# Kernel optimization log

Hardware: AMD Instinct MI355X
Metric: run time of the kernel (lower is better)

Reference implementation:

```python
"""Hybrid chunk-causal streaming-encoder trunk with parallel head groups (Hymba-style).

Each layer applies:
  x = x + W_out [ DiffAttn(h) || MultiScalePool(h) || ChunkBandAttn(h) ],  h = RMSNorm(x), all from ONE input projection
  x = x + ConvGatedFFN(RMSNorm(x))
and after DEPTH layers a final RMSNorm.
Input  x: (BATCH, SEQ, D_MODEL) float32.  Output: (BATCH, SEQ, D_MODEL).
"""
import math
import jax, jax.numpy as jnp
from jax import lax

D_MODEL = 1024
BATCH = 2
SEQ = 8192
DEPTH = 4

CHUNK = 64
Q_BLOCK = 128
HEAD_DIM = 64
A_HEADS = 4
A_V = 2 * HEAD_DIM
A_WIDTH = A_HEADS * A_V
B_GROUPS = 4
B_GROUP_DIM = 64
B_WIDTH = B_GROUPS * B_GROUP_DIM
POOL_WINDOWS = (2, 4, 8, 16)
C_HEADS = 4
C_WIDTH = C_HEADS * HEAD_DIM
C_LEFT_CHUNKS = 8
C_BAND = (C_LEFT_CHUNKS + 1) * CHUNK
REL_CLIP = 256
MIX_WIDTH = A_WIDTH + B_WIDTH + C_WIDTH
IN_SPLITS = (A_WIDTH, 2 * A_WIDTH, 3 * A_WIDTH, 3 * A_WIDTH + B_WIDTH,
             3 * A_WIDTH + B_WIDTH + C_WIDTH, 3 * A_WIDTH + B_WIDTH + 2 * C_WIDTH)
IN_WIDTH = 3 * A_WIDTH + B_WIDTH + 3 * C_WIDTH
D_FF = 2816
CONV_WIDTH = 3
EPS = 1e-5
NEG = -1e30


def rms_norm(x, g):
    xf = x.astype(jnp.float32)
    y = xf * lax.rsqrt(jnp.mean(xf * xf, axis=-1, keepdims=True) + EPS)
    return (y * g.astype(jnp.float32)).astype(x.dtype)


def diff_attention(q, k, v, lam, subln_g, lam_init):
    bsz, s_len, h = q.shape[:3]
    nb = s_len // Q_BLOCK
    q = q * (HEAD_DIM ** -0.5)
    qb = q.reshape(bsz, nb, Q_BLOCK, h, 2, HEAD_DIM).transpose(1, 0, 2, 3, 4, 5)
    k_chunk = jnp.arange(s_len) // CHUNK

    def block(args):
        q_i, i = args
        s = jnp.einsum('bqhmd,bkhmd->bhmqk', q_i, k).astype(jnp.float32)
        q_chunk = (i * Q_BLOCK + jnp.arange(Q_BLOCK)) // CHUNK
        mask = k_chunk[None, :] <= q_chunk[:, None]
        p = jax.nn.softmax(jnp.where(mask, s, NEG), axis=-1)
        a = p[:, :, 0] - lam * p[:, :, 1]
        return jnp.einsum('bhqk,bkhe->bqhe', a.astype(v.dtype), v)

    o = lax.map(block, (qb, jnp.arange(nb)))
    o = o.transpose(1, 0, 2, 3, 4).reshape(bsz, s_len, h, A_V)
    o = rms_norm(o, subln_g) * (1.0 - lam_init)
    return o.reshape(bsz, s_len, A_WIDTH)


def pool_mixer(u, pool_w, pool_scale):
    bsz, s_len, _ = u.shape
    uf = u.astype(jnp.float32).reshape(bsz, s_len, B_GROUPS, B_GROUP_DIM)
    cs = jnp.cumsum(uf, axis=1)
    t = jnp.arange(1, s_len + 1, dtype=jnp.float32)
    outs = []
    for g, w in enumerate(POOL_WINDOWS):
        c = cs[:, :, g]
        lagged = jnp.pad(c, ((0, 0), (w, 0), (0, 0)))[:, :s_len]
        cnt = jnp.minimum(t, float(w))[None, :, None]
        outs.append((c - lagged) / cnt - uf[:, :, g])
    d = jnp.stack(outs, axis=2)
    y = jnp.einsum('bsgc,gcd->bsgd', d, pool_w.astype(jnp.float32))
    y = y.reshape(bsz, s_len, B_WIDTH) * pool_scale.astype(jnp.float32)
    return y.astype(u.dtype)


def chunk_band_attention(q, k, v, rel_bias):
    bsz, s_len, h, d = q.shape
    nc = s_len // CHUNK
    qc = (q * (d ** -0.5)).reshape(bsz, nc, CHUNK, h, d)
    pad = ((0, 0), (C_LEFT_CHUNKS, 0), (0, 0), (0, 0), (0, 0))
    kp = jnp.pad(k.reshape(bsz, nc, CHUNK, h, d), pad)
    vp = jnp.pad(v.reshape(bsz, nc, CHUNK, h, d), pad)
    kb = jnp.concatenate([kp[:, j:j + nc] for j in range(C_LEFT_CHUNKS + 1)], axis=2)
    vb = jnp.concatenate([vp[:, j:j + nc] for j in range(C_LEFT_CHUNKS + 1)], axis=2)
    s = jnp.einsum('bcqhd,bckhd->bhcqk', qc, kb).astype(jnp.float32)
    slot = jnp.arange(C_BAND)
    rel = jnp.arange(CHUNK)[:, None] - (slot - C_LEFT_CHUNKS * CHUNK)[None, :]
    idx = jnp.clip(rel, -REL_CLIP, REL_CLIP) + REL_CLIP
    bias = rel_bias.astype(jnp.float32)[:, idx]
    valid = (jnp.arange(nc)[:, None] + slot[None, :] // CHUNK - C_LEFT_CHUNKS) >= 0
    s = jnp.where(valid[None, None, :, None, :], s + bias[None, :, None], NEG)
    p = jax.nn.softmax(s, axis=-1)
    o = jnp.einsum('bhcqk,bckhd->bcqhd', p.astype(v.dtype), vb)
    return o.reshape(bsz, s_len, C_WIDTH)


def conv_gated_ffn(h, w_up, conv_w, conv_b, w_down):
    s_len = h.shape[1]
    a, g = jnp.split(h @ w_up, 2, axis=-1)
    ap = jnp.pad(a, ((0, 0), (CONV_WIDTH - 1, 0), (0, 0)))
    a = conv_b + conv_w[0] * ap[:, 0:s_len]
    for j in range(1, CONV_WIDTH):
        a = a + conv_w[j] * ap[:, j:j + s_len]
    return (jax.nn.silu(a) * g) @ w_down


def setup_inputs(seed: int = 0) -> dict:
    key = jax.random.key(seed)
    ks = jax.random.split(key, 20)
    n = jax.random.normal
    f32 = jnp.float32
    return {
        "x": n(ks[0], (BATCH, SEQ, D_MODEL), f32),
        "attn_norm": 1.0 + 0.02 * n(ks[1], (DEPTH, D_MODEL), f32),
        "w_in": n(ks[2], (DEPTH, D_MODEL, IN_WIDTH), f32) * D_MODEL ** -0.5,
        "lam_q1": 0.1 * n(ks[3], (DEPTH, HEAD_DIM), f32),
        "lam_k1": 0.1 * n(ks[4], (DEPTH, HEAD_DIM), f32),
        "lam_q2": 0.1 * n(ks[5], (DEPTH, HEAD_DIM), f32),
        "lam_k2": 0.1 * n(ks[6], (DEPTH, HEAD_DIM), f32),
        "diff_subln": 1.0 + 0.02 * n(ks[7], (DEPTH, A_V), f32),
        "pool_w": n(ks[8], (DEPTH, B_GROUPS, B_GROUP_DIM, B_GROUP_DIM), f32) * B_GROUP_DIM ** -0.5,
        "pool_scale": 1.0 + 0.02 * n(ks[9], (DEPTH, B_WIDTH), f32),
        "rel_bias": 0.1 * n(ks[10], (DEPTH, C_HEADS, 2 * REL_CLIP + 1), f32),
        "w_out": n(ks[11], (DEPTH, MIX_WIDTH, D_MODEL), f32) * MIX_WIDTH ** -0.5,
        "ffn_norm": 1.0 + 0.02 * n(ks[12], (DEPTH, D_MODEL), f32),
        "w_up": n(ks[13], (DEPTH, D_MODEL, 2 * D_FF), f32) * D_MODEL ** -0.5,
        "conv_w": n(ks[14], (DEPTH, CONV_WIDTH, D_FF), f32) * CONV_WIDTH ** -0.5,
        "conv_b": 0.01 * n(ks[15], (DEPTH, D_FF), f32),
        "w_down": n(ks[16], (DEPTH, D_FF, D_MODEL), f32) * D_FF ** -0.5,
        "final_norm": 1.0 + 0.02 * n(ks[17], (D_MODEL,), f32),
    }


def reference(x, attn_norm, w_in, lam_q1, lam_k1, lam_q2, lam_k2, diff_subln, pool_w, pool_scale,
              rel_bias, w_out, ffn_norm, w_up, conv_w, conv_b, w_down, final_norm):
    bsz, s_len, _ = x.shape
    for l in range(DEPTH):
        h = rms_norm(x, attn_norm[l])
        proj = h @ w_in[l]
        qa, ka, va, ub, qc, kc, vc = jnp.split(proj, IN_SPLITS, axis=-1)
        lam_init = 0.8 - 0.6 * math.exp(-0.3 * l)
        lam = (jnp.exp(jnp.sum(lam_q1[l].astype(jnp.float32) * lam_k1[l].astype(jnp.float32)))
               - jnp.exp(jnp.sum(lam_q2[l].astype(jnp.float32) * lam_k2[l].astype(jnp.float32)))
               + lam_init)
        out_a = diff_attention(qa.reshape(bsz, s_len, A_HEADS, 2, HEAD_DIM),
                               ka.reshape(bsz, s_len, A_HEADS, 2, HEAD_DIM),
                               va.reshape(bsz, s_len, A_HEADS, A_V),
                               lam, diff_subln[l], lam_init)
        out_b = pool_mixer(ub, pool_w[l], pool_scale[l])
        out_c = chunk_band_attention(qc.reshape(bsz, s_len, C_HEADS, HEAD_DIM),
                                     kc.reshape(bsz, s_len, C_HEADS, HEAD_DIM),
                                     vc.reshape(bsz, s_len, C_HEADS, HEAD_DIM),
                                     rel_bias[l])
        mix = jnp.concatenate([out_a, out_b, out_c], axis=-1)
        x = x + mix @ w_out[l]
        x = x + conv_gated_ffn(rms_norm(x, ffn_norm[l]), w_up[l], conv_w[l], conv_b[l], w_down[l])
    return rms_norm(x, final_norm)
```

## Files before the change

### kernel.hip

```cpp
#include <hip/hip_runtime.h>
#include <hip/hip_cooperative_groups.h>
#include <cstdint>
#include <cstdio>
#include <cmath>
namespace cg = cooperative_groups;

constexpr int BATCH = 2, SEQ = 8192, DM = 1024, DEPTH = 4, M = BATCH * SEQ;
constexpr int INW = 2560, DFF = 2816, UPW = 2 * DFF;
constexpr float EPS = 1e-5f;
constexpr float LOG2E = 1.4426950408889634f;
constexpr float C2 = 0.125f * LOG2E;
constexpr int COL_KA = 512, COL_VA = 1024, COL_UB = 1536, COL_QC = 1792, COL_KC = 2048, COL_VC = 2304;

typedef unsigned short bf16_t;
typedef unsigned u32x4 __attribute__((ext_vector_type(4)));
typedef unsigned u32x2 __attribute__((ext_vector_type(2)));
typedef float f32x4 __attribute__((ext_vector_type(4)));
typedef float f32x2_t __attribute__((ext_vector_type(2)));
typedef __bf16 bf16x2_t __attribute__((ext_vector_type(2)));

constexpr size_t MiB = 1u << 20;
constexpr size_t WS_ROWSS = 304 * MiB;
constexpr size_t WS_W = 2 * MiB;
constexpr size_t W_LAYER = 23 * MiB + 512 * 1024, W_IN = 0, W_OUT = 5 * MiB, W_UP = 7 * MiB, W_DOWN = 18 * MiB;
// ... 589 lines not shown
    O=__builtin_amdgcn_mfma_f32_32x32x16_bf16(pa1,(bf16x8){LO[1][0],LO[1][1],LO[1][2],LO[1][3],HI[1][0],HI[1][1],HI[1][2],HI[1][3]},O,0,0,0); \
    O=__builtin_amdgcn_mfma_f32_32x32x16_bf16(pa2,(bf16x8){LO[2][0],LO[2][1],LO[2][2],LO[2][3],HI[2][0],HI[2][1],HI[2][2],HI[2][3]},O,0,0,0); \
    O=__builtin_amdgcn_mfma_f32_32x32x16_bf16(pa3,(bf16x8){LO[3][0],LO[3][1],LO[3][2],LO[3][3],HI[3][0],HI[3][1],HI[3][2],HI[3][3]},O,0,0,0); }while(0)
__device__ __forceinline__ void pv128(f32x16*o,lds_cptr vp,s16x4 (&loA)[4],s16x4 (&hiA)[4],bf16x8 pa0,bf16x8 pa1,bf16x8 pa2,bf16x8 pa3){
  s16x4 loB[4],hiB[4];
  PV128_RD(loB,hiB,vp,4096);      SBAR(); PV128_MM(o[0],loA,hiA); SBAR();
  PV128_RD(loA,hiA,vp,8192);      SBAR(); PV128_MM(o[1],loB,hiB); SBAR();
  PV128_RD(loB,hiB,vp,8192+4096); SBAR(); PV128_MM(o[2],loA,hiA); SBAR();
  PV128_MM(o[3],loB,hiB);
}
namespace dfa { constexpr int DK=0, DV=3*8192, DWS=DV+3*16384, DOST=0, BYTES=DWS+2048; }
template<int THR> __device__ __forceinline__ void diff_unit(int b,int qb,const bf16*Q,const bf16*__restrict__ K,const bf16*__restrict__ V,bf16*O,char*shm){
  int tid_=threadIdx.x; asm volatile("":"+v"(tid_)); const int tid=tid_,lane=tid&63,r32=lane&31,hi=lane>>5; const int wid=__builtin_amdgcn_readfirstlane(tid>>6);
  const long rowbase=(long)b*SEQ; const int q0=qb*QB;
  const bf16*Qw=Q+(rowbase+q0+wid*QBLK)*PQ;
  const bf16*Kh=K+rowbase*PQ,*Vh=V+rowbase*PQ;
  const unsigned lds0=(unsigned)(uintptr_t)shm;
  float*wsf=(float*)(shm+dfa::DWS)+wid*64;
  const bf16*ksrc=Kh+(long)lane*PQ+wid*8;
  const bf16*vsrc=Vh+(long)(16*(wid&3)+(lane>>2))*PQ+(wid>>2)*32+(lane&3)*8;
  const unsigned kdst=lds0+dfa::DK+wid*1024, vdst=lds0+dfa::DV+wid*1024;
  #define DFA_DMA(t,sK,sV) do{ glds16(ksrc+(long)(t)*KVBLK*PQ,(unsigned)__builtin_amdgcn_readfirstlane(kdst+(sK))); \
      glds16(vsrc+(long)(t)*KVBLK*PQ,(unsigned)__builtin_amdgcn_readfirstlane(vdst+(sV))); glds16(vsrc+(long)(t)*KVBLK*PQ+64,(unsigned)__builtin_amdgcn_readfirstlane(vdst+(sV)+8192)); }while(0)
  const lds_cptr vp0=(lds_cptr)shm+dfa::DV+((lane>>4)&1)*32+(lane&3)*8+(4*hi+((lane&15)>>2))*64;
  const int NT=(q0+QB)/KVBLK, tlast=NT-4+(wid>>1);
  DFA_DMA(0,0,0); DFA_DMA(1,8192,16384);
  bf16x8 qr[4];
  #pragma unroll
  for(int d0=0;d0<4;++d0)qr[d0]=*reinterpret_cast<const bf16x8*>(&Qw[(long)r32*PQ+d0*16+hi*8]);
  asm volatile("":"+v"(qr[0]),"+v"(qr[1]),"+v"(qr[2]),"+v"(qr[3]));
  float l_reg=0.f; f32x16 o[4]; o[0]=f32x16{}; o[1]=f32x16{}; o[2]=f32x16{}; o[3]=f32x16{}; f32x16 negm=f32x16{};
  int sK=0,sV=0,sK2=2*8192,sV2=2*16384;
  for(int t=0;t<NT;++t){
    if(t+1<NT){WAIT_BAR(3);}else{WAIT_BAR(0);}
    if(t+2<NT){DFA_DMA(t+2,sK2,sV2);}
    if(t<=tlast){
      f32x16 p0,p1; qkt(p0,p1,shm+dfa::DK+sK,qr,negm,r32,hi);
      const lds_cptr vpt=vp0+sV; s16x4 vlo0[4],vhi0[4]; PV128_RD(vlo0,vhi0,vpt,0); SBAR();
      float rm=p0[0];
      #pragma unroll
      for(int r=0;r<16;++r){rm=__builtin_fmaxf(rm,p0[r]);rm=__builtin_fmaxf(rm,p1[r]);}
      { auto rr=__builtin_amdgcn_permlane32_swap(__float_as_uint(rm),__float_as_uint(rm),false,false); rm=__builtin_fmaxf(__uint_as_float(rr[0]),__uint_as_float(rr[1])); }
      if(t==0||__any(rm>(float)THR)){
        const float dl=(t==0)?rm:__builtin_fmaxf(rm,0.f);
        #pragma unroll
        for(int r=0;r<16;++r){p0[r]-=dl;p1[r]-=dl;negm[r]-=dl;}
        if(t!=0){ const float f=__builtin_amdgcn_exp2f(-dl); l_reg*=f; if(hi==0)wsf[r32]=f; asm volatile("s_waitcnt lgkmcnt(0)":::"memory");
          #pragma unroll
          for(int r=0;r<16;++r){const float fr_=wsf[crow(r,hi)]; o[0][r]*=fr_; o[1][r]*=fr_; o[2][r]*=fr_; o[3][r]*=fr_;} }
      }
      float sacc=0.f;
      #pragma unroll
      for(int r=0;r<16;++r){p0[r]=__builtin_amdgcn_exp2f(p0[r]);p1[r]=__builtin_amdgcn_exp2f(p1[r]);sacc+=p0[r]+p1[r];}
      l_reg+=sacc;
      u32x4 pw0,pw1,pw2,pw3;
      pw0=(u32x4){cvtpk_s(p0[0],p0[1]),cvtpk_s(p0[2],p0[3]),cvtpk_s(p0[4],p0[5]),cvtpk_s(p0[6],p0[7])};
      pw1=(u32x4){cvtpk_s(p0[8],p0[9]),cvtpk_s(p0[10],p0[11]),cvtpk_s(p0[12],p0[13]),cvtpk_s(p0[14],p0[15])};
      pw2=(u32x4){cvtpk_s(p1[0],p1[1]),cvtpk_s(p1[2],p1[3]),cvtpk_s(p1[4],p1[5]),cvtpk_s(p1[6],p1[7])};
      pw3=(u32x4){cvtpk_s(p1[8],p1[9]),cvtpk_s(p1[10],p1[11]),cvtpk_s(p1[12],p1[13]),cvtpk_s(p1[14],p1[15])};
      SBAR(); pv128(o,vpt,vlo0,vhi0,__builtin_bit_cast(bf16x8,pw0),__builtin_bit_cast(bf16x8,pw1),__builtin_bit_cast(bf16x8,pw2),__builtin_bit_cast(bf16x8,pw3));
    }
    sK2=sK; sV2=sV; sK=(sK==2*8192)?0:sK+8192; sV=(sV==2*16384)?0:sV+16384;
  }
  asm volatile("s_waitcnt lgkmcnt(0)\n\ts_barrier":::"memory");
  {auto rr=__builtin_amdgcn_permlane32_swap(__float_as_uint(l_reg),__float_as_uint(l_reg),false,false);l_reg=__uint_as_float(rr[0])+__uint_as_float(rr[1]);}
  if(hi==0)wsf[32+r32]=l_reg;asm volatile("s_waitcnt lgkmcnt(0)":::"memory");
  float rli[16];
  #pragma unroll
  for(int r=0;r<16;++r)rli[r]=__builtin_amdgcn_rcpf(wsf[32+crow(r,hi)]);
  bf16*Ow=O+(rowbase+q0+wid*QBLK)*PO;
  { bf16*stg=(bf16*)(shm+dfa::DOST)+wid*4096;
    #pragma unroll
    for(int r=0;r<16;++r){const int orow=crow(r,hi);
      #pragma unroll
      for(int d0=0;d0<4;++d0)stg[orow*128+d0*32+r32]=__float2bfloat16(o[d0][r]*rli[r]);}
    asm volatile("s_waitcnt lgkmcnt(0)":::"memory");
    #pragma unroll
    for(int i=0;i<8;++i){const int idx=i*64+lane,row=idx>>4,ch=idx&15; const u32x4 v=*(const u32x4*)(stg+row*128+ch*8); ATTN_STORE16(Ow+(long)row*PO+ch*8,v);} }
  asm volatile("s_waitcnt lgkmcnt(0)\n\ts_barrier":::"memory");
  #undef DFA_DMA
}

namespace dfb { constexpr int NS=5, DK=0, DV=NS*8192, DWS=DV+NS*16384, DOST=0, BYTES=DWS+2048; }
template<int THR> __device__ __forceinline__ void diff_unit2(int b,int qb,const bf16*Q,const bf16*__restrict__ K,const bf16*__restrict__ V,bf16*O,char*shm){
  int tid_=threadIdx.x; asm volatile("":"+v"(tid_)); const int tid=tid_,lane=tid&63,r32=lane&31,hi=lane>>5; const int wid=__builtin_amdgcn_readfirstlane(tid>>6);
  const long rowbase=(long)b*SEQ; const int q0=qb*QB;
  const bf16*Qw=Q+(rowbase+q0+wid*QBLK)*PQ;
  const bf16*Kh=K+rowbase*PQ,*Vh=V+rowbase*PQ;
  const unsigned lds0=(unsigned)(uintptr_t)shm;
  float*wsf=(float*)(shm+dfb::DWS)+wid*64;
  const bf16*ksrc=Kh+(long)lane*PQ+wid*8;
  const bf16*vsrc=Vh+(long)(16*(wid&3)+(lane>>2))*PQ+(wid>>2)*32+(lane&3)*8;
  const unsigned kdst=lds0+dfb::DK+wid*1024, vdst=lds0+dfb::DV+wid*1024;
  #define DFB_DMA(t,s_) do{ glds16(ksrc+(long)(t)*KVBLK*PQ,(unsigned)__builtin_amdgcn_readfirstlane(kdst+s_*8192)); \
      glds16(vsrc+(long)(t)*KVBLK*PQ,(unsigned)__builtin_amdgcn_readfirstlane(vdst+s_*16384)); glds16(vsrc+(long)(t)*KVBLK*PQ+64,(unsigned)__builtin_amdgcn_readfirstlane(vdst+s_*16384+8192)); }while(0)
  const int vb0=(int)(lds0+dfb::DV)+((lane>>4)&1)*32+(lane&3)*8+(4*hi+((lane&15)>>2))*64;
  const int NT=(q0+QB)/KVBLK, tlast=NT-4+(wid>>1);
  const lds_cptr kp0=(lds_cptr)shm+dfb::DK+hi*1024+r32*16;
  DFB_DMA(0,0); DFB_DMA(1,1); DFB_DMA(2,2);
  bf16x8 qr[4];
  #pragma unroll
  for(int d0=0;d0<4;++d0)qr[d0]=*reinterpret_cast<const bf16x8*>(&Qw[(long)r32*PQ+d0*16+hi*8]);
  asm volatile("":"+v"(qr[0]),"+v"(qr[1]),"+v"(qr[2]),"+v"(qr[3]));
  float l_reg=0.f; f32x16 o[4]; o[0]=f32x16{}; o[1]=f32x16{}; o[2]=f32x16{}; o[3]=f32x16{}; f32x16 negm=f32x16{};
  f32x16 s0,s1;
  u32x4 pw0,pw1,pw2,pw3;
  #define DFB_SOFTMAX() do{ float sacc=0.f; _Pragma("unroll") for(int r=0;r<16;++r){s0[r]=__builtin_amdgcn_exp2f(s0[r]);s1[r]=__builtin_amdgcn_exp2f(s1[r]);sacc+=s0[r]+s1[r];} l_reg+=sacc; \
      pw0=(u32x4){cvtpk_s(s0[0],s0[1]),cvtpk_s(s0[2],s0[3]),cvtpk_s(s0[4],s0[5]),cvtpk_s(s0[6],s0[7])}; \
      pw1=(u32x4){cvtpk_s(s0[8],s0[9]),cvtpk_s(s0[10],s0[11]),cvtpk_s(s0[12],s0[13]),cvtpk_s(s0[14],s0[15])}; \
      pw2=(u32x4){cvtpk_s(s1[0],s1[1]),cvtpk_s(s1[2],s1[3]),cvtpk_s(s1[4],s1[5]),cvtpk_s(s1[6],s1[7])}; \
      pw3=(u32x4){cvtpk_s(s1[8],s1[9]),cvtpk_s(s1[10],s1[11]),cvtpk_s(s1[12],s1[13]),cvtpk_s(s1[14],s1[15])}; }while(0)
  #define DFB_PV(sv) do{ const int vbt=vb0+(sv)*16384; \
      pv(o,vbt,__builtin_bit_cast(bf16x8,pw0),__builtin_bit_cast(bf16x8,pw1),__builtin_bit_cast(bf16x8,pw2),__builtin_bit_cast(bf16x8,pw3)); \
      pv(o+2,vbt+8192,__builtin_bit_cast(bf16x8,pw0),__builtin_bit_cast(bf16x8,pw1),__builtin_bit_cast(bf16x8,pw2),__builtin_bit_cast(bf16x8,pw3)); }while(0)
  #define DFB_REF(FIRST) do{ float rm=s0[0]; _Pragma("unroll") for(int r=0;r<16;++r){rm=__builtin_fmaxf(rm,s0[r]);rm=__builtin_fmaxf(rm,s1[r]);} \
      { auto rr=__builtin_amdgcn_permlane32_swap(__float_as_uint(rm),__float_as_uint(rm),false,false); rm=__builtin_fmaxf(__uint_as_float(rr[0]),__uint_as_float(rr[1])); } \
      if((FIRST)||__any(rm>(float)THR)){ const float dl=(FIRST)?rm:__builtin_fmaxf(rm,0.f); \
        _Pragma("unroll") for(int r=0;r<16;++r){s0[r]-=dl;s1[r]-=dl;negm[r]-=dl;} \
        if(!(FIRST)){ const float f=__builtin_amdgcn_exp2f(-dl); l_reg*=f; if(hi==0)wsf[r32]=f; asm volatile("s_waitcnt lgkmcnt(0)":::"memory"); \
          _Pragma("unroll") for(int r=0;r<16;++r){const float fr_=wsf[crow(r,hi)]; o[0][r]*=fr_; o[1][r]*=fr_; o[2][r]*=fr_; o[3][r]*=fr_;} } } }while(0)
  WAIT_BAR(6); DFB_DMA(3,3);
  qkt(s0,s1,shm+dfb::DK,qr,negm,r32,hi);
  DFB_REF(true);
  int sc=1,sp=0,sn=4;
  for(int t=1;t<NT;++t){
    if(t+2<NT){WAIT_BAR(6);}else if(t+1<NT){WAIT_BAR(3);}else{WAIT_BAR(0);}
    if(t+3<NT){DFB_DMA(t+3,sn);}
    if(t<=tlast+1){
      DFB_SOFTMAX(); SBAR();
      if(t<=tlast){ qkt(s0,s1,shm+dfb::DK+sc*8192,qr,negm,r32,hi); SBAR(); }
      DFB_PV(sp); SBAR();
      if(t<=tlast){ DFB_REF(false); }
    }
    sp=sc; sc=(sc==4)?0:sc+1; sn=(sn==4)?0:sn+1;
  }
  if(tlast==NT-1){ DFB_SOFTMAX(); SBAR(); DFB_PV(sp); }
  asm volatile("s_waitcnt lgkmcnt(0)\n\ts_barrier":::"memory");
  {auto rr=__builtin_amdgcn_permlane32_swap(__float_as_uint(l_reg),__float_as_uint(l_reg),false,false);l_reg=__uint_as_float(rr[0])+__uint_as_float(rr[1]);}
  if(hi==0)wsf[32+r32]=l_reg;asm volatile("s_waitcnt lgkmcnt(0)":::"memory");
  float rli[16];
  #pragma unroll
  for(int r=0;r<16;++r)rli[r]=__builtin_amdgcn_rcpf(wsf[32+crow(r,hi)]);
  bf16*Ow=O+(rowbase+q0+wid*QBLK)*PO;
  { bf16*stg=(bf16*)(shm+dfb::DOST)+wid*4096;
    #pragma unroll
    for(int r=0;r<16;++r){const int orow=crow(r,hi);
      #pragma unroll
      for(int d0=0;d0<4;++d0)stg[orow*128+d0*32+r32]=__float2bfloat16(o[d0][r]*rli[r]);}
    asm volatile("s_waitcnt lgkmcnt(0)":::"memory");
    #pragma unroll
    for(int i=0;i<8;++i){const int idx=i*64+lane,row=idx>>4,ch=idx&15; const u32x4 v=*(const u32x4*)(stg+row*128+ch*8); ATTN_STORE16(Ow+(long)row*PO+ch*8,v);} }
  asm volatile("s_waitcnt lgkmcnt(0)\n\ts_barrier":::"memory");
  #undef DFB_DMA
  #undef DFB_SOFTMAX
  #undef DFB_PV
  #undef DFB_REF
}
constexpr int LDS_BIAS=LDS_BYTES;
__device__ __forceinline__ void band_unit(int b,int h,int qb,const bf16*Q,const bf16*__restrict__ K,const bf16*__restrict__ V,bf16*O,const float*__restrict__ relb,char*shm){
  int tid_=threadIdx.x; asm volatile("":"+v"(tid_)); const int tid=tid_,lane=tid&63,r32=lane&31,hi=lane>>5; const int wid=__builtin_amdgcn_readfirstlane(tid>>6);
  const long rowbase=(long)b*SEQ; const int q0=qb*QB;
  const bf16*Qw=Q+(rowbase+q0+wid*QBLK)*PQ;
  const bf16*Kh=K+rowbase*PQ,*Vh=V+rowbase*PQ;
  const unsigned lds0=(unsigned)(uintptr_t)shm;
  float*wsf=(float*)(shm+LDS_WS)+wid*64;
  float*biasL=(float*)(shm+LDS_BIAS);
  for(int i=tid;i<640;i+=512)biasL[i]=relb[h*513+(i<512?i:512)]*1.4426950408889634f;
  const bf16*ksrc=Kh+(long)lane*PQ+wid*8;
  const bf16*vsrc=Vh+(long)(16*(wid&3)+(lane>>2))*PQ+(wid>>2)*32+(lane&3)*8;
  const unsigned kdst=lds0+LDS_K+wid*1024, vdst=lds0+LDS_V+wid*1024;
  #define DMA_K(t,slot) glds16(ksrc+(long)(t)*KVBLK*PQ,(unsigned)__builtin_amdgcn_readfirstlane(kdst+(slot)))
  #define DMA_V(t,slot) glds16(vsrc+(long)(t)*KVBLK*PQ,(unsigned)__builtin_amdgcn_readfirstlane(vdst+(slot)))
  const int vb0=(int)(lds0+LDS_V)+((lane>>4)&1)*32+(lane&3)*8+(4*hi+((lane&15)>>2))*64;
  const char*Kbase=shm+LDS_K;
  const int c0=q0/KVBLK, cw=c0+(wid>>1);
  const int tlo=(c0<8)?0:c0-8, thi=c0+3;
  bf16x8 qr[4];
  #pragma unroll
  for(int d0=0;d0<4;++d0)qr[d0]=*reinterpret_cast<const bf16x8*>(&Qw[(long)r32*PQ+d0*16+hi*8]);
  asm volatile("":"+v"(qr[0]),"+v"(qr[1]),"+v"(qr[2]),"+v"(qr[3]));
  float m_run=-INFINITY,l_reg=0.f; f32x16 o[2]; o[0]=f32x16{}; o[1]=f32x16{}; const f32x16 zero=f32x16{};
  const int qabs=q0+wid*QBLK+r32;
  DMA_K(tlo,0);DMA_V(tlo,0);
  int sl=0;
  for(int t=tlo;t<=thi;++t){
    if(t<thi){DMA_K(t+1,sl^SLOTB);DMA_V(t+1,sl^SLOTB);WAIT_BAR(2);}else{WAIT_BAR(0);}
    if(t>=cw-8&&t<=cw){
      f32x16 p0,p1; qkt(p0,p1,Kbase+sl,qr,zero,r32,hi);
      if(cw-t>=5){ const float bc=biasL[512];
        #pragma unroll
        for(int r=0;r<16;++r){p0[r]+=bc;p1[r]+=bc;} }
      else{ const float*bp=biasL+(qabs-(t*KVBLK+4*hi)+256);
        #pragma unroll
        for(int r=0;r<16;++r){ p0[r]+=bp[-((r&3)+8*(r>>2))]; p1[r]+=bp[-((r&3)+8*(r>>2))-32]; } }
      float rm=p0[0];
      #pragma unroll
      for(int r=0;r<16;++r){rm=__builtin_fmaxf(rm,p0[r]);rm=__builtin_fmaxf(rm,p1[r]);}
      { auto rr=__builtin_amdgcn_permlane32_swap(__float_as_uint(rm),__float_as_uint(rm),false,false); rm=__builtin_fmaxf(__uint_as_float(rr[0]),__uint_as_float(rr[1])); }
      const float mn=__builtin_fmaxf(m_run,rm); const float f=__builtin_amdgcn_exp2f(m_run-mn); m_run=mn;
      float sacc=0.f;
      #pragma unroll
      for(int r=0;r<16;++r){p0[r]=__builtin_amdgcn_exp2f(p0[r]-mn);p1[r]=__builtin_amdgcn_exp2f(p1[r]-mn);sacc+=p0[r]+p1[r];}
      l_reg=l_reg*f+sacc;
      if(__any(f!=1.0f)){
      if(hi==0)wsf[r32]=f;
      asm volatile("s_waitcnt lgkmcnt(0)":::"memory");
      #pragma unroll
      for(int r=0;r<16;++r){const float fr_=wsf[crow(r,hi)]; o[0][r]*=fr_; o[1][r]*=fr_;} }
      u32x4 pw0,pw1,pw2,pw3;
      pw0=(u32x4){cvtpk_s(p0[0],p0[1]),cvtpk_s(p0[2],p0[3]),cvtpk_s(p0[4],p0[5]),cvtpk_s(p0[6],p0[7])};
      pw1=(u32x4){cvtpk_s(p0[8],p0[9]),cvtpk_s(p0[10],p0[11]),cvtpk_s(p0[12],p0[13]),cvtpk_s(p0[14],p0[15])};
      pw2=(u32x4){cvtpk_s(p1[0],p1[1]),cvtpk_s(p1[2],p1[3]),cvtpk_s(p1[4],p1[5]),cvtpk_s(p1[6],p1[7])};
      pw3=(u32x4){cvtpk_s(p1[8],p1[9]),cvtpk_s(p1[10],p1[11]),cvtpk_s(p1[12],p1[13]),cvtpk_s(p1[14],p1[15])};
      SBAR(); pv(o,vb0+sl,__builtin_bit_cast(bf16x8,pw0),__builtin_bit_cast(bf16x8,pw1),__builtin_bit_cast(bf16x8,pw2),__builtin_bit_cast(bf16x8,pw3));
    }
    asm volatile("s_waitcnt lgkmcnt(0)\n\ts_barrier":::"memory");
    sl^=SLOTB;
  }
  {auto rr=__builtin_amdgcn_permlane32_swap(__float_as_uint(l_reg),__float_as_uint(l_reg),false,false);l_reg=__uint_as_float(rr[0])+__uint_as_float(rr[1]);}
  if(hi==0)wsf[32+r32]=l_reg;asm volatile("s_waitcnt lgkmcnt(0)":::"memory");
  float rli[16];
  #pragma unroll
  for(int r=0;r<16;++r)rli[r]=__builtin_amdgcn_rcpf(wsf[32+crow(r,hi)]);
  bf16*Ow=O+(rowbase+q0+wid*QBLK)*PO;
  { bf16*stg=(bf16*)(shm+LDS_OST)+wid*2048;
    #pragma unroll
    for(int r=0;r<16;++r){const int orow=crow(r,hi);
      #pragma unroll
      for(int d0=0;d0<2;++d0)stg[orow*64+d0*32+r32]=__float2bfloat16(o[d0][r]*rli[r]);}
    asm volatile("s_waitcnt lgkmcnt(0)":::"memory");
    #pragma unroll
    for(int i=0;i<4;++i){const int row=i*8+(lane>>3),ch=lane&7; const u32x4 v=*(const u32x4*)(stg+row*64+ch*8); ATTN_STORE16(Ow+(long)row*PO+ch*8,v);} }
  asm volatile("s_waitcnt lgkmcnt(0)\n\ts_barrier":::"memory");
  #undef DMA_K
  #undef DMA_V
}
constexpr int ATTN_LDS_BYTES=LDS_BYTES+2560;
#undef SBAR
#undef WAIT_BAR
// ... 123 lines not shown
#define XB_XCNT(j)  (256  + 64 * (j))
#define XB_XSUB(j)  (1280 + 64 * (j))
#define XB_XGEN(j)  (2304 + 64 * (j))
#define XB_TOP      3328
#define XB_TOPGEN   3392
#define XCD_BAR_WORDS 3456
#define XB_SPIN_CAP (1u << 18)

__device__ __forceinline__ unsigned xb_ld(unsigned* p)              { return __hip_atomic_load(p, __ATOMIC_RELAXED, __HIP_MEMORY_SCOPE_AGENT); }
__device__ __forceinline__ unsigned xb_add(unsigned* p, unsigned v) { return __hip_atomic_fetch_add(p, v, __ATOMIC_RELAXED, __HIP_MEMORY_SCOPE_AGENT); }
__device__ __forceinline__ unsigned xb_xcc_id() { return (unsigned)__builtin_amdgcn_s_getreg((3 << 11) | 20) & 0xFu; }
#define XB_SPIN(cond, bar) do { unsigned _sp = 0; while (cond) { __builtin_amdgcn_s_sleep(1); \
    if ((++_sp & 255u) == 0u) { if (xb_ld(&(bar)[XB_TMO])) break; if (_sp > XB_SPIN_CAP) { atomicAdd(&(bar)[XB_TMO], 1u); break; } } } } while (0)

struct XcdBarrier {
    unsigned* bar; unsigned x;
    volatile LAS unsigned* st;
};

__device__ __forceinline__ XcdBarrier xcd_barrier_post(unsigned* bar, volatile LAS unsigned* st) {
    XcdBarrier b; b.bar = bar; b.x = xb_xcc_id(); b.st = st;
    if (threadIdx.x == 0) (void)xb_add(&bar[XB_XCNT(b.x)], 1u);
    return b;
}
__device__ __forceinline__ void xcd_barrier_complete(unsigned* bar, unsigned x, unsigned& nloc, unsigned& nx) {
    const unsigned G = gridDim.x * gridDim.y * gridDim.z;
    unsigned sum, cnt, mine, sp = 0u;
    for (;;) {
        sum = 0u; cnt = 0u; mine = 0u;
#pragma unroll
        for (unsigned j = 0; j < 16; ++j) { const unsigned c = xb_ld(&bar[XB_XCNT(j)]); sum += c; cnt += (c > 0u) ? 1u : 0u; mine = (j == x) ? c : mine; }
        if (sum == G) break;
        __builtin_amdgcn_s_sleep(1);
        if ((++sp & 255u) == 0u) { if (xb_ld(&bar[XB_TMO])) break; if (sp > XB_SPIN_CAP) { atomicAdd(&bar[XB_TMO], 1u); break; } }
    }
    nloc = mine > 0u ? mine : 1u; nx = cnt > 0u ? cnt : 1u;
}

__device__ __forceinline__ void xcd_barrier(const XcdBarrier& b) {
    asm volatile("s_waitcnt vmcnt(0)" ::: "memory");
    __syncthreads();
    if (threadIdx.x == 0) {
        unsigned* bar = b.bar;
        __builtin_amdgcn_s_waitcnt(0);
        unsigned nloc = b.st[0], nx = b.st[1];
        if (nloc == 0u) { xcd_barrier_complete(bar, b.x, nloc, nx); b.st[0] = nloc; b.st[1] = nx; }
        const unsigned old = xb_add(&bar[XB_XSUB(b.x)], 1u);
        const unsigned gen = old / nloc;
        if (old + 1u == (gen + 1u) * nloc) {
            __builtin_amdgcn_fence(__ATOMIC_RELEASE, "agent");
            asm volatile("s_waitcnt vmcnt(0)" ::: "memory");
            const unsigned og = xb_add(&bar[XB_TOP], 1u);
            const unsigned tg = og / nx;
            if (og + 1u == (tg + 1u) * nx) xb_add(&bar[XB_TOPGEN], 1u);
            else XB_SPIN(xb_ld(&bar[XB_TOPGEN]) == tg, bar);
            __builtin_amdgcn_fence(__ATOMIC_ACQUIRE, "agent");
            xb_add(&bar[XB_XGEN(b.x)], 1u);
            asm volatile("s_waitcnt vmcnt(0)" ::: "memory");
        } else {
            XB_SPIN(xb_ld(&bar[XB_XGEN(b.x)]) == gen, bar);
            __builtin_amdgcn_fence(__ATOMIC_ACQUIRE, "agent");
            asm volatile("s_waitcnt vmcnt(0)" ::: "memory");
        }
    }
    __syncthreads();
}

constexpr int LDS_BYTES = 147456;
__device__ __forceinline__ bool phase_exists(int p) { if (p == 0 || p == PH_FINAL) return true; const int s = (p - 1) % 10; return s != 9 && s != 7; }
__device__ __forceinline__ bool sync_after(int p) { if (p == 0) return true; const int s = (p - 1) % 10; return !(s == 1 || s == 2); }
__global__ void __launch_bounds__(512, 2) mega(Args a) {
    extern __shared__ __attribute__((aligned(16))) unsigned char lds[];
    cg::grid_group grid = cg::this_grid();
    const int G = gridDim.x, blk = blockIdx.x;
    const int vcu = (G % 8 == 0) ? (blk % 8) * (G / 8) + blk / 8 : blk;
    const int NGW = G * 8, NT = G * 512;
    unsigned char* ws = a.ws;
    float* rowss = (float*)(ws + WS_ROWSS);
    bf16_t* XG = (bf16_t*)(ws + WS_XG); bf16_t* PROJ = (bf16_t*)(ws + WS_PROJ); bf16_t* AO = (bf16_t*)(ws + WS_AO); bf16_t* MIX = (bf16_t*)(ws + WS_MIX);
    LAS unsigned char* lds3 = (LAS unsigned char*)lds;
    volatile LAS unsigned* bst = (volatile LAS unsigned*)(lds3 + 131072 + 64);
    if (threadIdx.x < 2) bst[threadIdx.x] = 0u;
    unsigned* barw = (unsigned*)ws;
    __syncthreads();
    XcdBarrier bar; bar.bar = barw; bar.x = 0; bar.st = bst;
    if (a.ph_hi - a.ph_lo > 1) bar = xcd_barrier_post(barw, bst);
    if (a.ph_lo < 0) grid.sync();
    for (int p = a.ph_lo; p < a.ph_hi; ++p) {
        if (!phase_exists(p)) continue;
        const int nrep = (p != 0 && p != PH_FINAL && ((PROBE_REP_MASK >> ((p - 1) % 10)) & 1)) ? 2 : ((p == 0 && (PROBE_REP_MASK & 0x400)) ? 2 : 1);
        for (int rep = 0; rep < nrep; ++rep) {
        if (rep) __syncthreads();
        int tid = threadIdx.x; asm volatile("" : "+v"(tid));
        const int lane = tid & 63, wave = __builtin_amdgcn_readfirstlane(tid >> 6), gw = blk * 8 + wave, gtid = blk * 512 + tid;
        if (p == 0) { transpose_phase(a, ws, lds3, gw, NGW, wave, lane); norm0_phase(a.in[0], XG, rowss, gw, NGW, lane); }
        else if (p == PH_FINAL) { final_phase(a.out, XG, rowss + (size_t)8 * RSS, a.in[17], gw, NGW, lane); }
        else {
            const int l = (p - 1) / 10, s = (p - 1) % 10;
            unsigned char* wl = ws + WS_W + (size_t)l * W_LAYER;
            if (s == 0) {
                pg8::Gemm g{XG, (const bf16_t*)(wl + W_IN), M, INW, DM, DM}; pg8::StaticOrder S; S.init(M, INW, G, blk);
                pg8::EpiScale E{PROJ, INW, rowss + (size_t)(2 * l) * RSS, 1};
                pg8::gemm_phase<pg8::EpiScale, pg8::StaticOrder, true, true>(lds3, g, S, E);
            } else if (s == 1) {
#if CFG_ATTN == 2
                for (int i = vcu; i < 512; i += G) { const int r = i >> 8, v = i & 255, combo = v >> 4, sI = v & 15;
                    const int qb = (r == 0) ? sI : 31 - sI, b = combo >> 3, hm = combo & 7, h = hm >> 1, m = hm & 1;
                    attn_body::diff_unit2<8>(b, qb, (const attn_body::bf16*)(PROJ + h * 128 + m * 64), (const attn_body::bf16*)(PROJ + COL_KA + h * 128 + m * 64),
                                            (const attn_body::bf16*)(PROJ + COL_VA + h * 128), (attn_body::bf16*)(AO + h * 256 + m * 128), (char*)lds); }
#elif CFG_ATTN
                for (int i = vcu; i < 1024; i += G) { const int r = i >> 8, v = i & 255, bh = v >> 3, sI = v & 7;
                    const int qb = (r == 0) ? sI : (r == 1) ? 15 - sI : (r == 2) ? 16 + sI : 31 - sI;
                    const int b = bh >> 4, vh = bh & 15, h = vh >> 2, m = (vh >> 1) & 1, e = vh & 1;
                    attn_body::attn_unit<8>(b, qb, (const attn_body::bf16*)(PROJ + h * 128 + m * 64), (const attn_body::bf16*)(PROJ + COL_KA + h * 128 + m * 64),
                                            (const attn_body::bf16*)(PROJ + COL_VA + h * 128 + e * 64), (attn_body::bf16*)(AO + vh * 64), (char*)lds); }
#else
                for (int it = gw; it < 4096; it += NGW) n_diff_item(PROJ, AO, 255 - (it >> 4), it & 15, lane);
#endif
                __syncthreads();
            } else if (s == 2) {
#if CFG_BAND
                for (int i = vcu; i < 256; i += G) { const int b = i >> 7, h = (i >> 5) & 3, qb = i & 31;
                    attn_body::band_unit(b, h, qb, (const attn_body::bf16*)(PROJ + COL_QC + h * 64), (const attn_body::bf16*)(PROJ + COL_KC + h * 64),
                                         (const attn_body::bf16*)(PROJ + COL_VC + h * 64), (attn_body::bf16*)(MIX + 768 + h * 64), a.in[10] + (size_t)l * 4 * 513, (char*)lds); }
#else
                for (int it = gw; it < 1024; it += NGW) n_band_item(PROJ, a.in[10] + (size_t)l * 4 * 513, MIX, it >> 2, it & 3, lane);
#endif
                __syncthreads();
            } else if (s == 3) pool_phase(a, l, PROJ, MIX, (float*)lds, blk, G, tid);
            else if (s == 4) combine_phase(a, l, AO, MIX, gw, NGW, lane);
            else if (s == 5) {
                pg8::Gemm g{MIX, (const bf16_t*)(wl + W_OUT), M, DM, DM, DM}; pg8::StaticOrder S; S.init(M, DM, G, blk);
                pg8::EpiResid E{XG, rowss + (size_t)(2 * l + 1) * RSS};
                pg8::gemm_phase<pg8::EpiResid, pg8::StaticOrder, true, true>(lds3, g, S, E);
            } else if (s == 6) {
                pg8::Gemm g{XG, (const bf16_t*)(wl + W_UP), M, UPW, DM, DM}; pg8::StaticOrder S; S.init(M, UPW, G, blk);
                pg8::EpiConvAct E{(bf16_t*)(ws + WS_ACT), rowss + (size_t)(2 * l + 1) * RSS, a.in[14] + (size_t)l * 3 * DFF, a.in[15] + (size_t)l * DFF, (float*)(ws + WS_HEADA), (float*)(ws + WS_HEADG), (float*)(ws + WS_HALO)};
                pg8::gemm_phase<pg8::EpiConvAct, pg8::StaticOrder, true, true>(lds3, g, S, E);
            }
            else if (s == 8) {
                pg8::Gemm g{(const bf16_t*)(ws + WS_ACT), (const bf16_t*)(wl + W_DOWN), M, DM, DFF, DFF}; pg8::StaticOrder S; S.init(M, DM, G, blk);
                { pg8::Unit u; for (int i = 0; S.next(i, u); ++i) convfix_rows(a, l, ws, u.pm, tid); }
                asm volatile("s_waitcnt vmcnt(0)" ::: "memory"); __syncthreads();
                pg8::EpiResid E{XG, rowss + (size_t)(2 * l + 2) * RSS};
                pg8::gemm_phase<pg8::EpiResid, pg8::StaticOrder, true, true>(lds3, g, S, E);
            }
        }
        }
        if (p + 1 < a.ph_hi) { if (sync_after(p)) xcd_barrier(bar); else __syncthreads(); }
    }
}

extern "C" void kernel_launch(void* const* d_in, const int* in_sizes, int n_in, void* d_out, int out_size, void* d_ws, size_t ws_size, hipStream_t stream) {
    static int grid = 0;
    if (grid == 0) {
        if (n_in != 18 || out_size != M * DM || ws_size < WS_END) { fprintf(stderr, "kernel_launch: unexpected shapes / workspace (n_in %d out %d ws %zu)\n", n_in, out_size, ws_size); grid = -1; return; }
        int dev = 0, cus = 0, per_cu = 0;
        (void)hipGetDevice(&dev); (void)hipDeviceGetAttribute(&cus, hipDeviceAttributeMultiprocessorCount, dev);
        if (hipFuncSetAttribute((const void*)mega, hipFuncAttributeMaxDynamicSharedMemorySize, LDS_BYTES) != hipSuccess) { fprintf(stderr, "hipFuncSetAttribute failed\n"); grid = -1; return; }
        if (hipOccupancyMaxActiveBlocksPerMultiprocessor(&per_cu, (const void*)mega, 512, LDS_BYTES) != hipSuccess || per_cu < 1) { fprintf(stderr, "occupancy query: %d\n", per_cu); per_cu = 1; }
        (void)hipGetLastError();
        grid = (cus > 0 ? cus : 256) * per_cu;
    }
    if (grid < 0) return;
    Args a{};
    for (int i = 0; i < 18; ++i) a.in[i] = (const float*)d_in[i];
    a.out = (float*)d_out; a.ws = (unsigned char*)d_ws;
    for (int l = 0; l < DEPTH; ++l) a.lam_init[l] = (float)(0.8 - 0.6 * exp(-0.3 * (double)l));
#if CFG_ONE_LAUNCH
    a.ph_lo = 0; a.ph_hi = PH_FINAL + 1;
    if (hipMemsetAsync(d_ws, 0, XCD_BAR_WORDS * sizeof(unsigned), stream) != hipSuccess) { fprintf(stderr, "kernel_launch: hipMemsetAsync of the barrier words failed\n"); return; }
    void* args[] = {&a};
    hipError_t e = hipLaunchCooperativeKernel((const void*)mega, dim3(grid), dim3(512), args, LDS_BYTES, stream);
    if (e != hipSuccess) fprintf(stderr, "cooperative launch failed: %s (grid %d)\n", hipGetErrorString(e), grid);
#else
    for (int p = 0; p <= PH_FINAL; ++p) { if (p != 0 && p != PH_FINAL && (((p - 1) % 10) == 9 || ((p - 1) % 10) == 7)) continue; a.ph_lo = p; a.ph_hi = p + 1; hipLaunchKernelGGL(mega, dim3(grid), dim3(512), LDS_BYTES, stream, a); }
#endif
}
```

Before: 3.182 ms.

## Interleave diff-attention softmax, PV MFMAs and K prefetch; zero barrier words in-kernel

Rewrites the diff-attention inner loop so exp2/pack of score slices, V transposed LDS reads, PV MFMAs and the next tile's K fragment loads are software-interleaved under an iglp_opt hint. QK^T is done as explicit MFMAs from prefetched registers, and the loop tail is folded into the main loop. This drops two LDS barriers per iteration and hides LDS latency behind matrix work, at the cost of more register pressure. Separately, the host memset of the barrier words is removed: block 0 zeroes them in-kernel and a grid.sync precedes the first XCD barrier post, saving one launch.

```diff
diff --git a/kernel.hip b/kernel.hip
--- a/kernel.hip
+++ b/kernel.hip
@@ -695,6 +695,9 @@
 }
 
 namespace dfb { constexpr int NS=5, DK=0, DV=NS*8192, DWS=DV+NS*16384, DOST=0, BYTES=DWS+2048; }
+#ifndef IGLP_MODE
+#define IGLP_MODE 1
+#endif
 template<int THR> __device__ __forceinline__ void diff_unit2(int b,int qb,const bf16*Q,const bf16*__restrict__ K,const bf16*__restrict__ V,bf16*O,char*shm){
   int tid_=threadIdx.x; asm volatile("":"+v"(tid_)); const int tid=tid_,lane=tid&63,r32=lane&31,hi=lane>>5; const int wid=__builtin_amdgcn_readfirstlane(tid>>6);
   const long rowbase=(long)b*SEQ; const int q0=qb*QB;
@@ -707,7 +710,7 @@
   const unsigned kdst=lds0+dfb::DK+wid*1024, vdst=lds0+dfb::DV+wid*1024;
   #define DFB_DMA(t,s_) do{ glds16(ksrc+(long)(t)*KVBLK*PQ,(unsigned)__builtin_amdgcn_readfirstlane(kdst+s_*8192)); \
       glds16(vsrc+(long)(t)*KVBLK*PQ,(unsigned)__builtin_amdgcn_readfirstlane(vdst+s_*16384)); glds16(vsrc+(long)(t)*KVBLK*PQ+64,(unsigned)__builtin_amdgcn_readfirstlane(vdst+s_*16384+8192)); }while(0)
-  const int vb0=(int)(lds0+dfb::DV)+((lane>>4)&1)*32+(lane&3)*8+(4*hi+((lane&15)>>2))*64;
+  const lds_cptr vp0=(lds_cptr)shm+dfb::DV+((lane>>4)&1)*32+(lane&3)*8+(4*hi+((lane&15)>>2))*64;
   const int NT=(q0+QB)/KVBLK, tlast=NT-4+(wid>>1);
   const lds_cptr kp0=(lds_cptr)shm+dfb::DK+hi*1024+r32*16;
   DFB_DMA(0,0); DFB_DMA(1,1); DFB_DMA(2,2);
@@ -732,22 +735,42 @@
         _Pragma("unroll") for(int r=0;r<16;++r){s0[r]-=dl;s1[r]-=dl;negm[r]-=dl;} \
         if(!(FIRST)){ const float f=__builtin_amdgcn_exp2f(-dl); l_reg*=f; if(hi==0)wsf[r32]=f; asm volatile("s_waitcnt lgkmcnt(0)":::"memory"); \
           _Pragma("unroll") for(int r=0;r<16;++r){const float fr_=wsf[crow(r,hi)]; o[0][r]*=fr_; o[1][r]*=fr_; o[2][r]*=fr_; o[3][r]*=fr_;} } } }while(0)
+  #define SC(c,j) (((c)<2)?s0[((c)&1)*8+(j)]:s1[((c)&1)*8+(j)])
+  #define SLICE(c,d,PW) do{ const float e0_=__builtin_amdgcn_exp2f(SC(c,2*(d))), e1_=__builtin_amdgcn_exp2f(SC(c,2*(d)+1)); sacc+=e0_; sacc+=e1_; PW[d]=cvtpk_s(e0_,e1_); }while(0)
+  #define VRD1(LO,HI,c,d) do{ LO[d]=vtr(vpt+((((d)>>1)*8192)+(((d)&1)*4096)+((c)*1024))); HI[d]=vtr(vpt+((((d)>>1)*8192)+(((d)&1)*4096)+((c)*1024)+512)); }while(0)
+  #define VFRAG(LO,HI,d) (bf16x8){LO[d][0],LO[d][1],LO[d][2],LO[d][3],HI[d][0],HI[d][1],HI[d][2],HI[d][3]}
+  #define GAP(d,P,LO,HI,TAIL) do{ o[d]=__builtin_amdgcn_mfma_f32_32x32x16_bf16(__builtin_bit_cast(bf16x8,P),VFRAG(LO,HI,d),o[d],0,0,0); TAIL; }while(0)
+  #define KRD2(j) do{ kf[2*(j)]=*(const __attribute__((address_space(3))) bf16x8*)(kpt+(j)*2048); kf[2*(j)+1]=*(const __attribute__((address_space(3))) bf16x8*)(kpt+(j)*2048+512); }while(0)
+  #define DFB_SMPV(sv,KTAIL0,KTAIL1,KTAIL2,KTAIL3) do{ const lds_cptr vpt=vp0+(sv)*16384; float sacc=0.f; u32x4 pa,pb; s16x4 alo[4],ahi[4],blo[4],bhi[4]; \
+      __builtin_amdgcn_iglp_opt(IGLP_MODE); VRD1(alo,ahi,0,0); VRD1(alo,ahi,0,1); VRD1(alo,ahi,0,2); VRD1(alo,ahi,0,3); \
+      SLICE(0,0,pa); SLICE(0,1,pa); SLICE(0,2,pa); SLICE(0,3,pa); \
+      GAP(0,pa,alo,ahi,SLICE(1,0,pb);VRD1(blo,bhi,1,0)); GAP(1,pa,alo,ahi,SLICE(1,1,pb);VRD1(blo,bhi,1,1)); GAP(2,pa,alo,ahi,SLICE(1,2,pb);VRD1(blo,bhi,1,2)); GAP(3,pa,alo,ahi,SLICE(1,3,pb);VRD1(blo,bhi,1,3)); \
+      GAP(0,pb,blo,bhi,SLICE(2,0,pa);VRD1(alo,ahi,2,0)); GAP(1,pb,blo,bhi,SLICE(2,1,pa);VRD1(alo,ahi,2,1)); GAP(2,pb,blo,bhi,SLICE(2,2,pa);VRD1(alo,ahi,2,2)); GAP(3,pb,blo,bhi,SLICE(2,3,pa);VRD1(alo,ahi,2,3)); \
+      GAP(0,pa,alo,ahi,SLICE(3,0,pb);VRD1(blo,bhi,3,0)); GAP(1,pa,alo,ahi,SLICE(3,1,pb);VRD1(blo,bhi,3,1)); GAP(2,pa,alo,ahi,SLICE(3,2,pb);VRD1(blo,bhi,3,2)); GAP(3,pa,alo,ahi,SLICE(3,3,pb);VRD1(blo,bhi,3,3)); \
+      GAP(0,pb,blo,bhi,KTAIL0); GAP(1,pb,blo,bhi,KTAIL1); GAP(2,pb,blo,bhi,KTAIL2); GAP(3,pb,blo,bhi,KTAIL3); \
+      l_reg+=sacc; }while(0)
+  #define DFB_QK() do{ \
+      s0=__builtin_amdgcn_mfma_f32_32x32x16_bf16(kf[0],qr[0],negm,0,0,0); s1=__builtin_amdgcn_mfma_f32_32x32x16_bf16(kf[1],qr[0],negm,0,0,0); \
+      s0=__builtin_amdgcn_mfma_f32_32x32x16_bf16(kf[2],qr[1],s0,0,0,0);   s1=__builtin_amdgcn_mfma_f32_32x32x16_bf16(kf[3],qr[1],s1,0,0,0); \
+      s0=__builtin_amdgcn_mfma_f32_32x32x16_bf16(kf[4],qr[2],s0,0,0,0);   s1=__builtin_amdgcn_mfma_f32_32x32x16_bf16(kf[5],qr[2],s1,0,0,0); \
+      s0=__builtin_amdgcn_mfma_f32_32x32x16_bf16(kf[6],qr[3],s0,0,0,0);   s1=__builtin_amdgcn_mfma_f32_32x32x16_bf16(kf[7],qr[3],s1,0,0,0); SBAR(); }while(0)
   WAIT_BAR(6); DFB_DMA(3,3);
   qkt(s0,s1,shm+dfb::DK,qr,negm,r32,hi);
   DFB_REF(true);
   int sc=1,sp=0,sn=4;
-  for(int t=1;t<NT;++t){
-    if(t+2<NT){WAIT_BAR(6);}else if(t+1<NT){WAIT_BAR(3);}else{WAIT_BAR(0);}
-    if(t+3<NT){DFB_DMA(t+3,sn);}
+  for(int t=1;t<=NT;++t){
+    if(t<NT){
+      if(t+2<NT){WAIT_BAR(6);}else if(t+1<NT){WAIT_BAR(3);}else{WAIT_BAR(0);}
+      if(t+3<NT){DFB_DMA(t+3,sn);}
+    }
+    const bool do_qk=(t<=tlast)&&(t<NT);
     if(t<=tlast+1){
-      DFB_SOFTMAX(); SBAR();
-      if(t<=tlast){ qkt(s0,s1,shm+dfb::DK+sc*8192,qr,negm,r32,hi); SBAR(); }
-      DFB_PV(sp); SBAR();
-      if(t<=tlast){ DFB_REF(false); }
+      bf16x8 kf[8]; const lds_cptr kpt=kp0+sc*8192;
+      DFB_SMPV(sp,if(do_qk)KRD2(0),if(do_qk)KRD2(1),if(do_qk)KRD2(2),if(do_qk)KRD2(3));
+      if(do_qk){ DFB_QK(); DFB_REF(false); }
     }
     sp=sc; sc=(sc==4)?0:sc+1; sn=(sn==4)?0:sn+1;
   }
-  if(tlast==NT-1){ DFB_SOFTMAX(); SBAR(); DFB_PV(sp); }
   asm volatile("s_waitcnt lgkmcnt(0)\n\ts_barrier":::"memory");
   {auto rr=__builtin_amdgcn_permlane32_swap(__float_as_uint(l_reg),__float_as_uint(l_reg),false,false);l_reg=__uint_as_float(rr[0])+__uint_as_float(rr[1]);}
   if(hi==0)wsf[32+r32]=l_reg;asm volatile("s_waitcnt lgkmcnt(0)":::"memory");
@@ -768,6 +791,14 @@
   #undef DFB_SOFTMAX
   #undef DFB_PV
   #undef DFB_REF
+  #undef SC
+  #undef SLICE
+  #undef VRD1
+  #undef VFRAG
+  #undef GAP
+  #undef KRD2
+  #undef DFB_SMPV
+  #undef DFB_QK
 }
 constexpr int LDS_BIAS=LDS_BYTES;
 __device__ __forceinline__ void band_unit(int b,int h,int qb,const bf16*Q,const bf16*__restrict__ K,const bf16*__restrict__ V,bf16*O,const float*__restrict__ relb,char*shm){
@@ -1057,10 +1088,9 @@
     volatile LAS unsigned* bst = (volatile LAS unsigned*)(lds3 + 131072 + 64);
     if (threadIdx.x < 2) bst[threadIdx.x] = 0u;
     unsigned* barw = (unsigned*)ws;
+    if (a.ph_hi - a.ph_lo > 1 && blk == 0) for (int i = threadIdx.x; i < XCD_BAR_WORDS; i += 512) __hip_atomic_store(barw + i, 0u, __ATOMIC_RELAXED, __HIP_MEMORY_SCOPE_AGENT);
     __syncthreads();
-    XcdBarrier bar; bar.bar = barw; bar.x = 0; bar.st = bst;
-    if (a.ph_hi - a.ph_lo > 1) bar = xcd_barrier_post(barw, bst);
-    if (a.ph_lo < 0) grid.sync();
+    XcdBarrier bar; bar.bar = barw; bar.x = 0; bar.st = bst; bool posted = false;
     for (int p = a.ph_lo; p < a.ph_hi; ++p) {
         if (!phase_exists(p)) continue;
         const int nrep = (p != 0 && p != PH_FINAL && ((PROBE_REP_MASK >> ((p - 1) % 10)) & 1)) ? 2 : ((p == 0 && (PROBE_REP_MASK & 0x400)) ? 2 : 1);
@@ -1122,7 +1152,7 @@
             }
         }
         }
-        if (p + 1 < a.ph_hi) { if (sync_after(p)) xcd_barrier(bar); else __syncthreads(); }
+        if (p + 1 < a.ph_hi) { if (sync_after(p)) { if (!posted) { grid.sync(); bar = xcd_barrier_post(barw, bst); posted = true; } else xcd_barrier(bar); } else __syncthreads(); }
     }
 }
 
@@ -1144,7 +1174,6 @@
     for (int l = 0; l < DEPTH; ++l) a.lam_init[l] = (float)(0.8 - 0.6 * exp(-0.3 * (double)l));
 #if CFG_ONE_LAUNCH
     a.ph_lo = 0; a.ph_hi = PH_FINAL + 1;
-    if (hipMemsetAsync(d_ws, 0, XCD_BAR_WORDS * sizeof(unsigned), stream) != hipSuccess) { fprintf(stderr, "kernel_launch: hipMemsetAsync of the barrier words failed\n"); return; }
     void* args[] = {&a};
     hipError_t e = hipLaunchCooperativeKernel((const void*)mega, dim3(grid), dim3(512), args, LDS_BYTES, stream);
     if (e != hipSuccess) fprintf(stderr, "cooperative launch failed: %s (grid %d)\n", hipGetErrorString(e), grid);
```

After: 3.151 ms. Within noise of the previous version (-1.0%).
